# Kernel optimization log

Hardware: AMD Instinct MI355X
Metric: run time of the kernel (lower is better)

Reference implementation:

```python
import jax
import jax.numpy as jnp
from jax import lax
import numpy as np

D_MODEL = 1024
BATCH = 32
SEQ = 2048
DEPTH = 1

CTX_LEN = 256
GRID_W = 64
N_SUBLAYERS = 3
D_FF = 2816
FFN_HALF = 0.5
GLA_HEADS = 4
GLA_DK = 64
GLA_DV = 128
GLA_GATE_RANK = 16
GLA_GATE_NORMALIZER = 16.0
HGRN_HEADS = 4
HGRN_DK = 128
HGRN_DV = 128
GLA_QK = GLA_HEADS * GLA_DK
GLA_V = GLA_HEADS * GLA_DV
HGRN_K = HGRN_HEADS * HGRN_DK
HGRN_V = HGRN_HEADS * HGRN_DV
MIX_WIDTH = GLA_V + HGRN_V
IN_SPLITS = (GLA_QK, GLA_QK, GLA_V, GLA_V, GLA_GATE_RANK, GLA_GATE_RANK, HGRN_K, HGRN_K, HGRN_K, HGRN_V, HGRN_V)
IN_WIDTH = sum(IN_SPLITS)
CHUNK = 32
LN_EPS = 1e-5
NORM_EPS = 1e-6
POS_THETA = 10000.0
DN_ALPHA = (2.0 * DEPTH) ** 0.25
DN_BETA = (8.0 * DEPTH) ** -0.25


def layer_norm(x, gain=None, bias=None):
    xf = x.astype(jnp.float32)
    mu = jnp.mean(xf, axis=-1, keepdims=True)
    var = jnp.mean(jnp.square(xf - mu), axis=-1, keepdims=True)
    y = (xf - mu) * lax.rsqrt(var + LN_EPS)
    if gain is not None:
        y = y * gain.astype(jnp.float32) + bias.astype(jnp.float32)
    return y.astype(x.dtype)


def modulate(x, m, i):
    return layer_norm(x) * (1.0 + m[:, 3 * i][:, None, :]) + m[:, 3 * i + 1][:, None, :]


def residual_post_norm(x, y, gate, weight, gain, bias):
    return layer_norm(DN_ALPHA * x + weight * gate[:, None, :] * y, gain, bias)


def swiglu(h, w_in, w_out):
    gate, up = jnp.split(h @ w_in, 2, axis=-1)
    return (jax.nn.silu(gate) * up) @ w_out


def sincos_2d(rows, width, dim):
    r = jnp.repeat(jnp.arange(rows), width)
    col = jnp.tile(jnp.arange(width), rows)
    quarter = dim // 4
    omega = 1.0 / POS_THETA ** (jnp.arange(quarter, dtype=jnp.float32) / quarter)

    def emb(p):
        a = p.astype(jnp.float32)[:, None] * omega[None, :]
        return jnp.concatenate([jnp.sin(a), jnp.cos(a)], axis=-1)

    return jnp.concatenate([emb(r), emb(col)], axis=-1)


def to_heads(a, n_heads):
    b, t, _ = a.shape
    return a.reshape(b, t, n_heads, -1).transpose(0, 2, 1, 3)


def from_heads(a):
    b, h, t, d = a.shape
    return a.transpose(0, 2, 1, 3).reshape(b, t, h * d)


def chunk_gated_linear_attention(q, k, v, log_f, s0):
    bsz, nh, t, _ = q.shape
    dv = v.shape[-1]
    n_chunks = t // CHUNK

    def split(a):
        return a.astype(jnp.float32).reshape(bsz, nh, n_chunks, CHUNK, a.shape[-1]).transpose(2, 0, 1, 3, 4)

    lower_tri = jnp.tril(jnp.ones((CHUNK, CHUNK), dtype=bool))

    def step(s, blk):
        qb, kb, vb, gb = blk
        b = jnp.cumsum(gb, axis=-2)
        b_last = b[..., -1:, :]
        q_dec = qb * jnp.exp(b)
        k_inv = kb * jnp.exp(-b)
        k_tail = kb * jnp.exp(b_last - b)
        att = jnp.where(lower_tri, jnp.einsum("bhik,bhjk->bhij", q_dec, k_inv), 0.0)
        o = jnp.einsum("bhij,bhjv->bhiv", att, vb) + jnp.einsum("bhik,bhkv->bhiv", q_dec, s)
        s_new = jnp.swapaxes(jnp.exp(b_last), -1, -2) * s + jnp.einsum("bhjk,bhjv->bhkv", k_tail, vb)
        return s_new, o

    s_final, o = lax.scan(step, s0.astype(jnp.float32), (split(q), split(k), split(v), split(log_f)))
    return o.transpose(1, 2, 0, 3, 4).reshape(bsz, nh, t, dv), s_final


def bidirectional_scan(lat, ctx):
    q, k_f, k_b, v, g_f, g_b = lat
    qc, kc_f, kc_b, vc, gc_f, gc_b = ctx

    def flip(a):
        return jnp.flip(a, axis=2)

    zero = jnp.zeros(qc.shape[:2] + (qc.shape[-1], vc.shape[-1]), jnp.float32)
    oc_f, sc_f = chunk_gated_linear_attention(qc, kc_f, vc, gc_f, zero)
    oc_b, sc_b = chunk_gated_linear_attention(flip(qc), flip(kc_b), flip(vc), flip(gc_b), zero)
    o_f, _ = chunk_gated_linear_attention(q, k_f, v, g_f, sc_f)
    o_b, _ = chunk_gated_linear_attention(flip(q), flip(k_b), flip(v), flip(g_b), sc_b)
    return o_f + flip(o_b), oc_f + flip(oc_b)


def mixer_features(h, w_in, a2_f, a2_b, a_bias_f, a_bias_b, lb_f, lb_b):
    split_points = np.cumsum(IN_SPLITS)[:-1].tolist()
    (g_q, g_k, g_v, g_gate, g_lr_f, g_lr_b, r_q, r_f_f, r_f_b, r_i, r_gate) = jnp.split(h @ w_in, split_points, axis=-1)

    def gla_log_decay(lr, a2, bias):
        return to_heads(jax.nn.log_sigmoid((lr @ a2 + bias).astype(jnp.float32)) / GLA_GATE_NORMALIZER, GLA_HEADS)

    def hgrn_forget(z, lb):
        f = lb + (1.0 - lb) * jax.nn.sigmoid(z.astype(jnp.float32))
        return to_heads(jnp.log(f), HGRN_HEADS), to_heads(1.0 - f, HGRN_HEADS)

    k_gla = to_heads(g_k, GLA_HEADS)
    gla = (to_heads(g_q * GLA_DK ** -0.5, GLA_HEADS), k_gla, k_gla, to_heads(g_v, GLA_HEADS),
           gla_log_decay(g_lr_f, a2_f, a_bias_f), gla_log_decay(g_lr_b, a2_b, a_bias_b))
    logf_f, k_f = hgrn_forget(r_f_f, lb_f)
    logf_b, k_b = hgrn_forget(r_f_b, lb_b)
    hgrn = (to_heads(jax.nn.silu(r_q) * HGRN_DK ** -0.5, HGRN_HEADS), k_f, k_b, to_heads(r_i, HGRN_HEADS), logf_f, logf_b)
    return gla, hgrn, g_gate, r_gate


def gated_head_norm(o, gain, gate):
    o = o * lax.rsqrt(jnp.mean(jnp.square(o), axis=-1, keepdims=True) + NORM_EPS) * gain.astype(jnp.float32)
    return from_heads(o) * jax.nn.silu(gate.astype(jnp.float32))


def token_mixer(h, hc, with_ctx_output, w_in, a2_f, a2_b, a_bias_f, a_bias_b, lb_f, lb_b, gla_gain, hgrn_gain, w_out):
    gla, hgrn, gla_gate, hgrn_gate = mixer_features(h, w_in, a2_f, a2_b, a_bias_f, a_bias_b, lb_f, lb_b)
    gla_c, hgrn_c, gla_gate_c, hgrn_gate_c = mixer_features(hc, w_in, a2_f, a2_b, a_bias_f, a_bias_b, lb_f, lb_b)
    o_gla, oc_gla = bidirectional_scan(gla, gla_c)
    o_hgrn, oc_hgrn = bidirectional_scan(hgrn, hgrn_c)

    def project(o1, g1, o2, g2):
        merged = jnp.concatenate([gated_head_norm(o1, gla_gain, g1), gated_head_norm(o2, hgrn_gain, g2)], axis=-1)
        return merged.astype(w_out.dtype) @ w_out

    y = project(o_gla, gla_gate, o_hgrn, hgrn_gate)
    yc = project(oc_gla, gla_gate_c, oc_hgrn, hgrn_gate_c) if with_ctx_output else None
    return y, yc


def trunk_layer(x, xc, m, mc, update_ctx, ln_gain, ln_bias, ffn1_w_in, ffn1_w_out, w_mix_in,
                a2_f, a2_b, a_bias_f, a_bias_b, lb_f, lb_b, gla_gain, hgrn_gain, w_mix_out, ffn2_w_in, ffn2_w_out):
    x = residual_post_norm(x, swiglu(modulate(x, m, 0), ffn1_w_in, ffn1_w_out), m[:, 2], FFN_HALF, ln_gain[0], ln_bias[0])
    xc = residual_post_norm(xc, swiglu(modulate(xc, mc, 0), ffn1_w_in, ffn1_w_out), mc[:, 2], FFN_HALF, ln_gain[0], ln_bias[0])
    y, yc = token_mixer(modulate(x, m, 1), modulate(xc, mc, 1), update_ctx, w_mix_in, a2_f, a2_b, a_bias_f, a_bias_b,
                        lb_f, lb_b, gla_gain, hgrn_gain, w_mix_out)
    x = residual_post_norm(x, y, m[:, 5], 1.0, ln_gain[1], ln_bias[1])
    x = residual_post_norm(x, swiglu(modulate(x, m, 2), ffn2_w_in, ffn2_w_out), m[:, 8], FFN_HALF, ln_gain[2], ln_bias[2])
    if update_ctx:
        xc = residual_post_norm(xc, yc, mc[:, 5], 1.0, ln_gain[1], ln_bias[1])
        xc = residual_post_norm(xc, swiglu(modulate(xc, mc, 2), ffn2_w_in, ffn2_w_out), mc[:, 8], FFN_HALF, ln_gain[2], ln_bias[2])
    return x, xc


def setup_inputs(seed: int = 0) -> dict:
    key = jax.random.key(seed)
    ks = jax.random.split(key, 24)
    f32 = jnp.float32

    def w(k, shape, fan_in, scale=1.0):
        return jax.random.normal(k, shape, f32) * (scale * fan_in ** -0.5)

    def noise(k, shape, scale):
        return jax.random.normal(k, shape, f32) * scale

    n_mod = 3 * N_SUBLAYERS
    return {
        "x": jax.random.normal(ks[0], (BATCH, SEQ, D_MODEL), f32),
        "c": jax.random.normal(ks[1], (BATCH, D_MODEL), f32),
        "ctx": jax.random.normal(ks[2], (BATCH, CTX_LEN, D_MODEL), f32),
        "c_ctx": jax.random.normal(ks[3], (D_MODEL,), f32),
        "w_ada": w(ks[4], (DEPTH, D_MODEL, n_mod * D_MODEL), D_MODEL, 0.5),
        "b_ada": noise(ks[5], (DEPTH, n_mod * D_MODEL), 0.02),
        "ln_gain": 1.0 + noise(ks[6], (DEPTH, N_SUBLAYERS, D_MODEL), 0.05),
        "ln_bias": noise(ks[7], (DEPTH, N_SUBLAYERS, D_MODEL), 0.02),
        "ffn1_w_in": w(ks[8], (DEPTH, D_MODEL, 2 * D_FF), D_MODEL),
        "ffn1_w_out": w(ks[9], (DEPTH, D_FF, D_MODEL), D_FF, DN_BETA),
        "w_mix_in": w(ks[10], (DEPTH, D_MODEL, IN_WIDTH), D_MODEL),
        "gla_a2_fwd": w(ks[11], (DEPTH, GLA_GATE_RANK, GLA_QK), GLA_GATE_RANK),
        "gla_a2_bwd": w(ks[12], (DEPTH, GLA_GATE_RANK, GLA_QK), GLA_GATE_RANK),
        "gla_a_bias_fwd": noise(ks[13], (DEPTH, GLA_QK), 0.1),
        "gla_a_bias_bwd": noise(ks[14], (DEPTH, GLA_QK), 0.1),
        "hgrn_lb_logits": noise(ks[15], (2, DEPTH + 1, HGRN_K), 0.1),
        "gla_norm_gain": 1.0 + noise(ks[16], (DEPTH, GLA_DV), 0.05),
        "hgrn_norm_gain": 1.0 + noise(ks[17], (DEPTH, HGRN_DV), 0.05),
        "w_mix_out": w(ks[18], (DEPTH, MIX_WIDTH, D_MODEL), MIX_WIDTH, DN_BETA),
        "ffn2_w_in": w(ks[19], (DEPTH, D_MODEL, 2 * D_FF), D_MODEL),
        "ffn2_w_out": w(ks[20], (DEPTH, D_FF, D_MODEL), D_FF, DN_BETA),
    }


def reference(x, c, ctx, c_ctx, w_ada, b_ada, ln_gain, ln_bias, ffn1_w_in, ffn1_w_out, w_mix_in,
              gla_a2_fwd, gla_a2_bwd, gla_a_bias_fwd, gla_a_bias_bwd, hgrn_lb_logits,
              gla_norm_gain, hgrn_norm_gain, w_mix_out, ffn2_w_in, ffn2_w_out):
    bsz, n_tok, d = x.shape
    rows = n_tok // GRID_W
    x = x + sincos_2d(rows, GRID_W, d).astype(x.dtype)[None]
    xc = ctx
    lb = jnp.cumsum(jax.nn.softmax(hgrn_lb_logits.astype(jnp.float32), axis=1), axis=1)
    n_mod = 3 * N_SUBLAYERS
    for l in range(DEPTH):
        m = (jax.nn.silu(c) @ w_ada[l] + b_ada[l]).reshape(bsz, n_mod, d)
        mc = (jax.nn.silu(c_ctx) @ w_ada[l] + b_ada[l]).reshape(1, n_mod, d)
        x, xc = trunk_layer(x, xc, m, mc, l < DEPTH - 1, ln_gain[l], ln_bias[l], ffn1_w_in[l], ffn1_w_out[l], w_mix_in[l],
                            gla_a2_fwd[l], gla_a2_bwd[l], gla_a_bias_fwd[l], gla_a_bias_bwd[l], lb[0, l], lb[1, l],
                            gla_norm_gain[l], hgrn_norm_gain[l], w_mix_out[l], ffn2_w_in[l], ffn2_w_out[l])
    return x
```

## Files before the change

kernel.hip:

```cpp
#include <hip/hip_runtime.h>
#include <hip/hip_cooperative_groups.h>
#include <cstdio>
#include <cstdint>
namespace cg = cooperative_groups;
namespace pg8 {
#define PG8_LAS __attribute__((address_space(3)))
typedef unsigned short bf16_t;
typedef short bf16x8 __attribute__((ext_vector_type(8)));
typedef float f32x4 __attribute__((ext_vector_type(4)));
typedef unsigned u32x4 __attribute__((ext_vector_type(4)));
constexpr int BM = 256, BK = 64, HALF = 128, HTB = HALF * BK * 2  , STAGE_BYTES = 8 * HTB, NXCD = 8, WGM = 8;

__host__ __device__ __forceinline__ int lds_byte(int r, int c) { const int st = (r >> 4) * 2 + (c >> 5), rr = r & 15, cc = c & 31, ob = rr * 64 + cc * 2; return st * 1024 + (ob ^ (((ob >> 9) & 1) << 5)); }
__host__ __device__ __forceinline__ void stage_rc(int b, int& R, int& C) { const int st = b / 1024, sb = b % 1024, swz = sb ^ (((sb >> 9) & 1) << 5); R = (st >> 1) * 16 + swz / 64; C = (st & 1) * 32 + (swz % 64) / 2; }
__host__ __device__ __forceinline__ int perm32(int rho) { const int n = rho >> 4, i = rho & 15; return 8 * (i >> 2) + 4 * n + (i & 3); }

struct Unit { int pm, pn; };
struct Gemm { const bf16_t* A; const bf16_t* Bt; int M, N, K; };

struct StaticOrder {
    int nM, nN, nwg, G, c;
    __host__ __device__ void init(int M, int N, int G_, int c_) { nM = M / BM; nN = N / BM; nwg = nM * nN; G = G_; c = c_; }
    __host__ __device__ bool next(int i, Unit& u) const {
        const long L = (long)i * G + c; if (L >= nwg) return false;
        int wgid = (int)L; { const int q = nwg / NXCD, r = nwg % NXCD, xcd = wgid % NXCD, off = wgid / NXCD; wgid = (xcd < r ? xcd * (q + 1) : r * (q + 1) + (xcd - r) * q) + off; }
        const int nig = WGM * nN, gid = wgid / nig, fm = gid * WGM, gsz = (nM - fm) < WGM ? (nM - fm) : WGM;
        u.pm = fm + ((wgid % nig) % gsz); u.pn = (wgid % nig) / gsz; return true;
    }
    __device__ __forceinline__ void a_ready(const Unit&) const {}
    __device__ __forceinline__ void done(const Unit&) const {}
};

__device__ __forceinline__ unsigned cvt_pk_bf16(float lo, float hi) { unsigned r; asm volatile("v_cvt_pk_bf16_f32 %0, %1, %2" : "=v"(r) : "v"(lo), "v"(hi)); return r; }
typedef float f32x2 __attribute__((ext_vector_type(2)));
__device__ __forceinline__ float silu_f(float g) { return g * __builtin_amdgcn_rcpf(1.0f + __builtin_amdgcn_exp2f(-1.44269504089f * g)); }
struct EpiBf16Plain {
    static constexpr bool PERM = true, AFTER_DRAIN = false;
    bf16_t* O; int ldc;
    __device__ __forceinline__ void operator()(const f32x4 (&acc)[2][2][4][2], const Unit& u, int wr, int wc, int fr, int fq) const {
        const int row0 = u.pm * BM + wr * 64 + fr; const int col0 = u.pn * BM + wc * 32 + 8 * fq;
#pragma unroll
        for (int ai = 0; ai < 2; ++ai)
#pragma unroll
            for (int m = 0; m < 4; ++m) { bf16_t* rowp = O + (size_t)(row0 + ai * HALF + m * 16) * ldc + col0;
#pragma unroll
                for (int bj = 0; bj < 2; ++bj) { const f32x4 v0 = acc[ai][bj][m][0], v1 = acc[ai][bj][m][1];
                    u32x4 w; w.x = cvt_pk_bf16(v0[0], v0[1]); w.y = cvt_pk_bf16(v0[2], v0[3]); w.z = cvt_pk_bf16(v1[0], v1[1]); w.w = cvt_pk_bf16(v1[2], v1[3]);
                    *(u32x4*)(rowp + bj * HALF) = w; } }
    }
};
struct EpiSwiGLU {
    static constexpr bool PERM = true, AFTER_DRAIN = false;
    bf16_t* O; int ldc;
    __device__ __forceinline__ void operator()(const f32x4 (&acc)[2][2][4][2], const Unit& u, int wr, int wc, int fr, int fq) const {
        const int row0 = u.pm * BM + wr * 64 + fr; const int col0 = u.pn * HALF + wc * 32 + 8 * fq;
#pragma unroll
        for (int ai = 0; ai < 2; ++ai)
#pragma unroll
            for (int m = 0; m < 4; ++m) { bf16_t* rowp = O + (size_t)(row0 + ai * HALF + m * 16) * ldc + col0;
                const f32x4 g0 = acc[ai][0][m][0], g1 = acc[ai][0][m][1], u0 = acc[ai][1][m][0], u1 = acc[ai][1][m][1];
                u32x4 w;
                w.x = cvt_pk_bf16(silu_f(g0[0]) * u0[0], silu_f(g0[1]) * u0[1]); w.y = cvt_pk_bf16(silu_f(g0[2]) * u0[2], silu_f(g0[3]) * u0[3]);
                w.z = cvt_pk_bf16(silu_f(g1[0]) * u1[0], silu_f(g1[1]) * u1[1]); w.w = cvt_pk_bf16(silu_f(g1[2]) * u1[2], silu_f(g1[3]) * u1[3]);
                *(u32x4*)rowp = w; }
    }
};
struct EpiResid {
    static constexpr bool PERM = false, AFTER_DRAIN = false;
    float* Xlat; float* Xctx; const float* mtab; int gate_idx; float w; float alpha;
    __device__ __forceinline__ void operator()(const f32x4 (&acc)[2][2][4][2], const Unit& u, int wr, int wc, int fr, int fq) const {
        const bool lat = u.pm < 256; const int b = lat ? (u.pm >> 3) : 32;
        const float* g = mtab + ((size_t)b * 9 + gate_idx) * 1024;
        float* X = lat ? Xlat + (size_t)u.pm * BM * 1024 : Xctx + (size_t)(u.pm - 256) * BM * 1024;
        const int col0 = u.pn * BM + wc * 32 + 4 * fq;
#pragma unroll
        for (int bj = 0; bj < 2; ++bj)
#pragma unroll
            for (int n = 0; n < 2; ++n) { const int col = col0 + bj * HALF + n * 16; f32x4 gv = *(const f32x4*)(g + col); gv = gv * w;
#pragma unroll
                for (int ai = 0; ai < 2; ++ai)
#pragma unroll
// ... 169 lines not shown
    for (int i = 0; i < 32; ++i) { const int kk = 2 * i + (lane >> 5); scr[kk * 33 + (lane & 31)] = W[(size_t)(k0 + kk) * N + n0 + (lane & 31)]; }
    LDS_WAIT(); asm volatile("" ::: "memory");
    const int c = lane & 7;
#pragma unroll
    for (int j = 0; j < 4; ++j) { const int n = (lane >> 3) + 8 * j; const LAS float* s = scr + (8 * c) * 33 + n;
        u32x4 o; o.x = pk2(s[0 * 33], s[1 * 33]); o.y = pk2(s[2 * 33], s[3 * 33]); o.z = pk2(s[4 * 33], s[5 * 33]); o.w = pk2(s[6 * 33], s[7 * 33]);
        *(u32x4*)(WT + (size_t)(r0 + n) * K + k0 + 8 * c) = o; }
    LDS_WAIT(); asm volatile("" ::: "memory");
}
__device__ __forceinline__ void p0_prologue(const Args& a, LAS unsigned char* lds) {
    const int tid = threadIdx.x, lane = tid & 63, wave = tid >> 6;
    const int G = gridDim.x, gw = blockIdx.x * 8 + wave, NGW = G * 8;
    unsigned char* ws = a.ws;
    {
        LAS float* scr = (LAS float*)(lds + wave * 16384);
        constexpr int I_IN = (D / 64) * (2 * DFF / 32), I_OUT = (DFF / 64) * (D / 32), I_MIX = (D / 64) * (4128 / 32), I_MO = (D / 64) * (D / 32);
        constexpr int NITEMS = 2 * I_IN + 2 * I_OUT + I_MIX + I_MO;
        for (int it = gw; it < NITEMS; it += NGW) {
            int r = it;
            if (r < I_IN) { p0_transpose_item(a.ffn1_w_in, D, 2 * DFF, (bf16*)(ws + WS_W1IN), 1, scr, r, lane); continue; } r -= I_IN;
            if (r < I_IN) { p0_transpose_item(a.ffn2_w_in, D, 2 * DFF, (bf16*)(ws + WS_W2IN), 1, scr, r, lane); continue; } r -= I_IN;
            if (r < I_OUT) { p0_transpose_item(a.ffn1_w_out, DFF, D, (bf16*)(ws + WS_W1OUT), 0, scr, r, lane); continue; } r -= I_OUT;
            if (r < I_OUT) { p0_transpose_item(a.ffn2_w_out, DFF, D, (bf16*)(ws + WS_W2OUT), 0, scr, r, lane); continue; } r -= I_OUT;
            if (r < I_MIX) { p0_transpose_item(a.w_mix_in, D, 4128, (bf16*)(ws + WS_WMIX), 2, scr, r, lane); continue; } r -= I_MIX;
            p0_transpose_item(a.w_mix_out, D, D, (bf16*)(ws + WS_WMO), 0, scr, r, lane);
        }
        u32x4* z = (u32x4*)((bf16*)(ws + WS_WMIX) + (size_t)4128 * D);
        for (int i = blockIdx.x * 512 + tid; i < 224 * D / 8; i += G * 512) z[i] = (u32x4){0u, 0u, 0u, 0u};
        float* tab = (float*)(ws + WS_TAB);
        for (int i = blockIdx.x * 512 + tid; i < 64 * 256; i += G * 512) { const int p = i >> 8, q = i & 255;
            const float omega = 1.0f / powf(10000.0f, (float)q * (1.0f / 256.0f)); const float ang = (float)p * omega;
            tab[p * 512 + q] = sinf(ang); tab[p * 512 + 256 + q] = cosf(ang); }
    }
    __syncthreads();
    for (int item = blockIdx.x; item < 9216 / 64; item += G) {
        LAS float* sc = (LAS float*)lds;
        for (int i = tid; i < 33 * 1024; i += 512) { const float v = i < 32 * 1024 ? a.c[i] : a.c_ctx[i - 32 * 1024]; sc[i] = v / (1.0f + __expf(-v)); }
        __syncthreads();
        float acc[33];
#pragma unroll
        for (int b = 0; b < 33; ++b) acc[b] = 0.f;
        const int n = item * 64 + lane;
        for (int k = wave * 128; k < wave * 128 + 128; ++k) { const float wv = a.w_ada[(size_t)k * 9216 + n];
#pragma unroll
            for (int b = 0; b < 33; ++b) acc[b] += sc[b * 1024 + k] * wv; }
        __syncthreads();
        LAS float* red = (LAS float*)lds;
#pragma unroll
        for (int b = 0; b < 33; ++b) red[(wave * 33 + b) * 64 + lane] = acc[b];
        __syncthreads();
        float* mt = (float*)(ws + WS_M);
        for (int i = tid; i < 33 * 64; i += 512) { const int b = i >> 6, l = i & 63; float s = 0.f;
#pragma unroll
            for (int w = 0; w < 8; ++w) s += red[(w * 33 + b) * 64 + l];
            mt[(size_t)b * 9216 + item * 64 + l] = s + a.b_ada[item * 64 + l]; }
        __syncthreads();
    }
}

template <int MODE>
__device__ __forceinline__ void ln_pass(const Args& a, int sub, int li, int nrows) {
    const int tid = threadIdx.x, lane = tid & 63, wave = tid >> 6;
    const int gw = blockIdx.x * 8 + wave, NGW = gridDim.x * 8;
    const float* mt = (const float*)(a.ws + WS_M);
    const float* tab = (const float*)(a.ws + WS_TAB);
    float* xc = (float*)(a.ws + WS_XC);
// ... 10 lines not shown
                v[0] += *((const f32x4*)tr + lane); v[1] += *((const f32x4*)tr + lane + 64); v[2] += *((const f32x4*)tcl + lane); v[3] += *((const f32x4*)tcl + lane + 64); }
#pragma unroll
            for (int j = 0; j < 4; ++j) *((f32x4*)Xrow + lane + 64 * j) = v[j];
        } else {
            float s = 0.f;
#pragma unroll
            for (int j = 0; j < 4; ++j) { v[j] = *((const f32x4*)Xrow + lane + 64 * j); s += (v[j].x + v[j].y) + (v[j].z + v[j].w); }
            const float mean = wave_sum(s) * (1.f / D); float s2 = 0.f;
#pragma unroll
            for (int j = 0; j < 4; ++j) { v[j] = v[j] - mean; s2 += (v[j].x * v[j].x + v[j].y * v[j].y) + (v[j].z * v[j].z + v[j].w * v[j].w); }
            const float rstd = 1.f / sqrtf(wave_sum(s2) * (1.f / D) + LN_EPS);
            const float* gn = a.ln_gain + li * D; const float* bs = a.ln_bias + li * D;
#pragma unroll
            for (int j = 0; j < 4; ++j) { const f32x4 g4 = *((const f32x4*)gn + lane + 64 * j), b4 = *((const f32x4*)bs + lane + 64 * j); v[j] = v[j] * rstd * g4 + b4; *((f32x4*)Xrow + lane + 64 * j) = v[j]; }
        }
        if (MODE != 2) {
            float s = 0.f;
#pragma unroll
            for (int j = 0; j < 4; ++j) s += (v[j].x + v[j].y) + (v[j].z + v[j].w);
            const float mean = wave_sum(s) * (1.f / D); float s2 = 0.f;
#pragma unroll
            for (int j = 0; j < 4; ++j) { v[j] = v[j] - mean; s2 += (v[j].x * v[j].x + v[j].y * v[j].y) + (v[j].z * v[j].z + v[j].w * v[j].w); }
            const float rstd = 1.f / sqrtf(wave_sum(s2) * (1.f / D) + LN_EPS);
            const float* m0 = mt + ((size_t)b * 9 + 3 * sub) * D; const float* m1 = m0 + D;
            u32x2* o8 = (u32x2*)(H + (size_t)r * D) + lane;
#pragma unroll
            for (int j = 0; j < 4; ++j) { const f32x4 s4 = *((const f32x4*)m0 + lane + 64 * j), t4 = *((const f32x4*)m1 + lane + 64 * j);
                const f32x4 h = v[j] * rstd * (s4 + 1.0f) + t4; u32x2 w; w.x = pk2(h.x, h.y); w.y = pk2(h.z, h.w); o8[64 * j] = w; }
        }
    }
}
__device__ __forceinline__ float silu_q(float g) { return g * __builtin_amdgcn_rcpf(1.0f + __expf(-g)); }

#define MFMA32(a_, b_, c_) __builtin_amdgcn_mfma_f32_32x32x16_bf16((a_), (b_), (c_), 0, 0, 0)
typedef float f32x2_t __attribute__((ext_vector_type(2)));
typedef __bf16 bf16x2_t __attribute__((ext_vector_type(2)));
__device__ __forceinline__ unsigned cvtpk(float lo, float hi) { f32x2_t v = {lo, hi}; bf16x2_t b = __builtin_convertvector(v, bf16x2_t); return __builtin_bit_cast(unsigned, b); }
__device__ __forceinline__ bf16x8 pack8(const f32x16& x, int s) {
    u32x4 p; p.x = cvtpk(x[8 * s], x[8 * s + 1]); p.y = cvtpk(x[8 * s + 2], x[8 * s + 3]); p.z = cvtpk(x[8 * s + 4], x[8 * s + 5]); p.w = cvtpk(x[8 * s + 6], x[8 * s + 7]);
    return __builtin_bit_cast(bf16x8, p);
}
__device__ __forceinline__ int scan_base(int s, int dir, int b) {
    if (s < 8) return MLAT + b * TC + 32 * (dir ? 7 - s : s);
    return b * T + 32 * (dir ? 63 - (s - 8) : s - 8);
}
template <int DK>
__device__ __forceinline__ void scan_item(const Args& a, LAS unsigned char* lds, const int b, const int head) {
    constexpr bool HGR = (DK == 128);
    constexpr int TPT = DK / 8, NG = 32 / TPT, QS = DK + 8, TS = 40;
    constexpr int OFF_QD = 0, OFF_KI = OFF_QD + 32 * QS * 2, OFF_KT = OFF_KI + 32 * QS * 2, OFF_VT = OFF_KT + DK * TS * 2, OFF_DEC = OFF_VT + 128 * TS * 2,
                  OFF_CS = OFF_DEC + DK * 4, OFF_SSQ = OFF_CS + NG * DK * 4, DIRB = 40960;
    static_assert(OFF_SSQ + 512 <= DIRB, "scan LDS map");
    const int tid = threadIdx.x, lane = tid & 63, wave = tid >> 6, dir = wave >> 2, dvq = wave & 3, gt = tid & 255;
    const int l31 = lane & 31, h = lane >> 5;
    LAS unsigned char* L = lds + dir * DIRB;
    LAS bf16* QD = (LAS bf16*)(L + OFF_QD); LAS bf16* KI = (LAS bf16*)(L + OFF_KI); LAS bf16* KT = (LAS bf16*)(L + OFF_KT); LAS bf16* VT = (LAS bf16*)(L + OFF_VT);
    LAS float* DEC = (LAS float*)(L + OFF_DEC); LAS float* CS = (LAS float*)(L + OFF_CS); LAS float* SSQ = (LAS float*)(L + OFF_SSQ);
    const bf16* F = (const bf16*)(a.ws + WS_FEAT);
    bf16* OB = (bf16*)(a.ws + WS_OB); bf16* MG = (bf16*)(a.ws + WS_H);
    const int c = gt % DK, tg = gt / DK;
    const int vn = gt & 127, vth = gt >> 7;
    float lbv = 0.f, abias = 0.f; float a2c[16];
#pragma unroll
    for (int r = 0; r < 16; ++r) a2c[r] = 0.f;
    if (HGR) { const float* lg = a.lb_logits + dir * 1024 + head * 128 + c; lbv = 1.0f / (1.0f + __expf(lg[512] - lg[0])); }
    else { const float* a2 = dir ? a.a2_b : a.a2_f;
#pragma unroll
        for (int r = 0; r < 16; ++r) a2c[r] = a2[r * 256 + head * 64 + c];
        abias = (dir ? a.abias_b : a.abias_f)[head * 64 + c]; }
    const int qcol = HGR ? HQ + head * 128 + c : GQ + head * 64 + c;
    const int kcol = HGR ? (dir ? HFB : HFF) + head * 128 + c : GK + head * 64 + c;
    const int vcol = (HGR ? HI : GV) + head * 128 + vn;
    const int lrcol = dir ? LRB : LRF;
    const int gcol = (HGR ? HG : GG) + head * 128;
    const int mcol = (HGR ? 512 : 0) + head * 128;
    const float* gain = HGR ? a.hgrn_gain : a.gla_gain;
    const float qscale = HGR ? 0.08838834764831845f : 0.125f;

    f32x16 S[DK / 32];
#pragma unroll
    for (int t = 0; t < DK / 32; ++t)
#pragma unroll
        for (int r = 0; r < 16; ++r) S[t][r] = 0.f;

    unsigned short rq[TPT], rk[TPT], rv[16];
#define SCAN_LOAD(s_) do { const int base_ = scan_base((s_), dir, b); \
        _Pragma("unroll") for (int i = 0; i < TPT; ++i) { const int ti = tg * TPT + i; const size_t row = (size_t)(base_ + (dir ? 31 - ti : ti)); \
            rq[i] = F[row * FW + qcol]; rk[i] = F[row * FW + kcol]; } \
        _Pragma("unroll") for (int i = 0; i < 16; ++i) { const int ti = 16 * vth + i; const size_t row = (size_t)(base_ + (dir ? 31 - ti : ti)); rv[i] = F[row * FW + vcol]; } } while (0)
    SCAN_LOAD(0);
    for (int s = 0; s < 72; ++s) {
        const bool is_out = s >= 8, second = s >= 40;
        const int base = scan_base(s, dir, b);
        float bl[TPT], qv[TPT], kv[TPT]; float run = 0.f;
#pragma unroll
        for (int i = 0; i < TPT; ++i) {
            float q = bf2f(rq[i]), g, k;
            if (HGR) { const float zf = bf2f(rk[i]); const float sg = __builtin_amdgcn_rcpf(1.0f + __expf(-zf)); const float f = lbv + (1.0f - lbv) * sg; g = __logf(f); k = 1.0f - f; q = silu_q(q) * qscale; }
            else { float z = abias; const int ti = tg * TPT + i; const size_t row = (size_t)(base + (dir ? 31 - ti : ti));
                u32x4 rl[2]; rl[0] = *(const u32x4*)(F + row * FW + lrcol); rl[1] = *(const u32x4*)(F + row * FW + lrcol + 8);
#pragma unroll
                for (int w = 0; w < 4; ++w) { const unsigned u0 = rl[w >> 1][(w & 1) * 2], u1 = rl[w >> 1][(w & 1) * 2 + 1];
                    z += __builtin_bit_cast(float, u0 << 16) * a2c[4 * w] + __builtin_bit_cast(float, u0 & 0xffff0000u) * a2c[4 * w + 1]
                       + __builtin_bit_cast(float, u1 << 16) * a2c[4 * w + 2] + __builtin_bit_cast(float, u1 & 0xffff0000u) * a2c[4 * w + 3]; }
                g = (fminf(z, 0.f) - __logf(1.0f + __expf(-fabsf(z)))) * 0.0625f; k = bf2f(rk[i]); q = q * qscale; }
            run += g; bl[i] = run; qv[i] = q; kv[i] = k;
        }
        CS[tg * DK + c] = run;
        { u32x4 w0, w1;
          w0.x = rv[0] | ((unsigned)rv[1] << 16); w0.y = rv[2] | ((unsigned)rv[3] << 16); w0.z = rv[4] | ((unsigned)rv[5] << 16); w0.w = rv[6] | ((unsigned)rv[7] << 16);
          w1.x = rv[8] | ((unsigned)rv[9] << 16); w1.y = rv[10] | ((unsigned)rv[11] << 16); w1.z = rv[12] | ((unsigned)rv[13] << 16); w1.w = rv[14] | ((unsigned)rv[15] << 16);
          *(LAS u32x4*)(VT + vn * TS + 16 * vth) = w0; *(LAS u32x4*)(VT + vn * TS + 16 * vth + 8) = w1; }
        __syncthreads();
        float prefix = 0.f, btot = 0.f;
#pragma unroll
        for (int t = 0; t < NG; ++t) { const float v = CS[t * DK + c]; btot += v; if (t < tg) prefix += v; }
        const float dec = __expf(btot);
        unsigned ktp[TPT / 2];
#pragma unroll
        for (int i = 0; i < TPT; i += 2) {
            const float e0 = __expf(prefix + bl[i]), e1 = __expf(prefix + bl[i + 1]);
            const float ki0 = kv[i] * __builtin_amdgcn_rcpf(e0), ki1 = kv[i + 1] * __builtin_amdgcn_rcpf(e1);
            if (is_out) { const int ti = tg * TPT + i;
                QD[ti * QS + c] = (bf16)f2bf(qv[i] * e0); QD[(ti + 1) * QS + c] = (bf16)f2bf(qv[i + 1] * e1);
                KI[ti * QS + c] = (bf16)f2bf(ki0); KI[(ti + 1) * QS + c] = (bf16)f2bf(ki1); }
            ktp[i >> 1] = cvtpk(ki0 * dec, ki1 * dec);
        }
#pragma unroll
        for (int i = 0; i < TPT / 8; ++i) { u32x4 w; w.x = ktp[4 * i]; w.y = ktp[4 * i + 1]; w.z = ktp[4 * i + 2]; w.w = ktp[4 * i + 3]; *(LAS u32x4*)(KT + c * TS + tg * TPT + 8 * i) = w; }
        if (tg == 0) DEC[c] = dec;
        if (s + 1 < 72) SCAN_LOAD(s + 1);
        __syncthreads();
        f32x16 OT;
#pragma unroll
        for (int r = 0; r < 16; ++r) OT[r] = 0.f;
        if (is_out) {
            f32x16 accT;
#pragma unroll
            for (int r = 0; r < 16; ++r) accT[r] = 0.f;
#pragma unroll
            for (int s2 = 0; s2 < DK / 16; ++s2) {
                const bf16x8 ka = *(const LAS bf16x8*)(KI + l31 * QS + 16 * s2 + 8 * h);
                const bf16x8 qb = *(const LAS bf16x8*)(QD + l31 * QS + 16 * s2 + 8 * h);
                accT = MFMA32(ka, qb, accT);
            }
#pragma unroll
            for (int r = 0; r < 16; ++r) { const int j = (r & 3) + 8 * (r >> 2) + 4 * h; if (j > l31) accT[r] = 0.f; }
#pragma unroll
            for (int u = 0; u < 2; ++u) {
                const bf16x8 ab = pack8(accT, u);
                const s16x4 lo = *(const LAS s16x4*)(VT + (32 * dvq + l31) * TS + 16 * u + 4 * h);
                const s16x4 hi = *(const LAS s16x4*)(VT + (32 * dvq + l31) * TS + 16 * u + 8 + 4 * h);
                const bf16x8 va = __builtin_shufflevector(lo, hi, 0, 1, 2, 3, 4, 5, 6, 7);
                OT = MFMA32(va, ab, OT);
            }
#pragma unroll
            for (int t = 0; t < DK / 32; ++t)
#pragma unroll
                for (int u = 0; u < 2; ++u) {
                    const bf16x8 sa = pack8(S[t], u);
                    const s16x4 lo = *(const LAS s16x4*)(QD + l31 * QS + 32 * t + 16 * u + 4 * h);
                    const s16x4 hi = *(const LAS s16x4*)(QD + l31 * QS + 32 * t + 16 * u + 8 + 4 * h);
                    const bf16x8 qb = __builtin_shufflevector(lo, hi, 0, 1, 2, 3, 4, 5, 6, 7);
                    OT = MFMA32(sa, qb, OT);
                }
        }
#pragma unroll
        for (int t = 0; t < DK / 32; ++t) {
#pragma unroll
            for (int g4 = 0; g4 < 4; ++g4) { const f32x4 d4 = *(const LAS f32x4*)(DEC + 32 * t + 8 * g4 + 4 * h);
                S[t][4 * g4] *= d4.x; S[t][4 * g4 + 1] *= d4.y; S[t][4 * g4 + 2] *= d4.z; S[t][4 * g4 + 3] *= d4.w; }
#pragma unroll
            for (int u = 0; u < 2; ++u) {
                const bf16x8 ka = *(const LAS bf16x8*)(KT + (32 * t + l31) * TS + 16 * u + 8 * h);
                const bf16x8 vb = *(const LAS bf16x8*)(VT + (32 * dvq + l31) * TS + 16 * u + 8 * h);
                S[t] = MFMA32(ka, vb, S[t]);
            }
        }
        if (is_out) {
            const size_t row = (size_t)(base + (dir ? 31 - l31 : l31));
            if (!second) {
#pragma unroll
                for (int g4 = 0; g4 < 4; ++g4) { u32x2 w; w.x = cvtpk(OT[4 * g4], OT[4 * g4 + 1]); w.y = cvtpk(OT[4 * g4 + 2], OT[4 * g4 + 3]);
                    *(u32x2*)(OB + row * D + mcol + 32 * dvq + 8 * g4 + 4 * h) = w; }
            } else {
                float ss = 0.f;
#pragma unroll
                for (int g4 = 0; g4 < 4; ++g4) { const u32x2 w = *(const u32x2*)(OB + row * D + mcol + 32 * dvq + 8 * g4 + 4 * h);
                    OT[4 * g4] += __builtin_bit_cast(float, w.x << 16); OT[4 * g4 + 1] += __builtin_bit_cast(float, w.x & 0xffff0000u);
                    OT[4 * g4 + 2] += __builtin_bit_cast(float, w.y << 16); OT[4 * g4 + 3] += __builtin_bit_cast(float, w.y & 0xffff0000u); }
#pragma unroll
                for (int r = 0; r < 16; ++r) ss += OT[r] * OT[r];
                ss += __shfl_xor(ss, 32);
                if (h == 0) SSQ[dvq * 32 + l31] = ss;
                __syncthreads();
                const float tot = (SSQ[l31] + SSQ[32 + l31]) + (SSQ[64 + l31] + SSQ[96 + l31]);
                const float rs = 1.0f / sqrtf(tot * (1.0f / 128.0f) + NORM_EPS);
#pragma unroll
                for (int g4 = 0; g4 < 4; ++g4) { const int vc = 32 * dvq + 8 * g4 + 4 * h;
                    const u32x2 gw = *(const u32x2*)(F + row * FW + gcol + vc); const f32x4 gn = *(const f32x4*)(gain + vc);
                    const float y0 = OT[4 * g4] * rs * gn.x * silu_q(__builtin_bit_cast(float, gw.x << 16)), y1 = OT[4 * g4 + 1] * rs * gn.y * silu_q(__builtin_bit_cast(float, gw.x & 0xffff0000u));
                    const float y2 = OT[4 * g4 + 2] * rs * gn.z * silu_q(__builtin_bit_cast(float, gw.y << 16)), y3 = OT[4 * g4 + 3] * rs * gn.w * silu_q(__builtin_bit_cast(float, gw.y & 0xffff0000u));
                    u32x2 w; w.x = cvtpk(y0, y1); w.y = cvtpk(y2, y3);
                    *(u32x2*)(MG + row * D + mcol + vc) = w; }
            }
        }
        __syncthreads();
    }
#undef SCAN_LOAD
}

__global__ void __launch_bounds__(512, 2) mega(Args a) {
    extern __shared__ __attribute__((aligned(16))) unsigned char lds_raw[];
    LAS unsigned char* lds = (LAS unsigned char*)lds_raw;
    cg::grid_group grid = cg::this_grid();
    unsigned char* ws = a.ws;
    const int lo = a.ph_lo, hi = a.ph_hi;
#define IN(k) (lo <= (k) && (k) < hi)
#define SEAM(k) do { if (IN(k) && IN((k) + 1)) grid.sync(); } while (0)
    float* xc = (float*)(ws + WS_XC); const float* mt = (const float*)(ws + WS_M);
    pg8::bf16_t* H = (pg8::bf16_t*)(ws + WS_H); pg8::bf16_t* HID = (pg8::bf16_t*)(ws + WS_FEAT); pg8::bf16_t* FEAT = (pg8::bf16_t*)(ws + WS_FEAT);
    const int G = gridDim.x, cu = blockIdx.x;

    if (IN(0)) p0_prologue(a, lds);
    SEAM(0);
    if (IN(1)) ln_pass<0>(a, 0, 0, MALL);
    SEAM(1);
    if (IN(2)) { pg8::Gemm g{H, (const pg8::bf16_t*)(ws + WS_W1IN), MALL, 2 * DFF, D}; pg8::StaticOrder S; S.init(MALL, 2 * DFF, G, cu);
        pg8::EpiSwiGLU E{HID, DFF}; pg8::gemm_phase<pg8::EpiSwiGLU, pg8::StaticOrder, true, true>(lds, g, S, E); }
    SEAM(2);
    if (IN(3)) { pg8::Gemm g{HID, (const pg8::bf16_t*)(ws + WS_W1OUT), MALL, D, DFF}; pg8::StaticOrder S; S.init(MALL, D, G, cu);
        pg8::EpiResid E{a.out, xc, mt, 2, 0.5f, DN_ALPHA}; pg8::gemm_phase<pg8::EpiResid, pg8::StaticOrder, true, true>(lds, g, S, E); }
    SEAM(3);
    if (IN(4)) ln_pass<1>(a, 1, 0, MALL);
    SEAM(4);
    if (IN(5)) { pg8::Gemm g{H, (const pg8::bf16_t*)(ws + WS_WMIX), MALL, FW, D}; pg8::StaticOrder S; S.init(MALL, FW, G, cu);
        pg8::EpiBf16Plain E{FEAT, FW}; pg8::gemm_phase<pg8::EpiBf16Plain, pg8::StaticOrder, true, true>(lds, g, S, E); }
    SEAM(5);
    if (IN(6)) {
        if (cu < 256) { const int item = cu; const int b = item >> 3, grp = (item >> 2) & 1, head = item & 3;
            if (grp) scan_item<128>(a, lds, b, head); else scan_item<64>(a, lds, b, head); }
    }
    SEAM(6);
    if (IN(7)) { pg8::Gemm g{H, (const pg8::bf16_t*)(ws + WS_WMO), MLAT, D, D}; pg8::StaticOrder S; S.init(MLAT, D, G, cu);
        pg8::EpiResid E{a.out, xc, mt, 5, 1.0f, DN_ALPHA}; pg8::gemm_phase<pg8::EpiResid, pg8::StaticOrder, true, true>(lds, g, S, E); }
    SEAM(7);
    if (IN(8)) ln_pass<1>(a, 2, 1, MLAT);
    SEAM(8);
    if (IN(9)) { pg8::Gemm g{H, (const pg8::bf16_t*)(ws + WS_W2IN), MLAT, 2 * DFF, D}; pg8::StaticOrder S; S.init(MLAT, 2 * DFF, G, cu);
        pg8::EpiSwiGLU E{HID, DFF}; pg8::gemm_phase<pg8::EpiSwiGLU, pg8::StaticOrder, true, true>(lds, g, S, E); }
    SEAM(9);
    if (IN(10)) { pg8::Gemm g{HID, (const pg8::bf16_t*)(ws + WS_W2OUT), MLAT, D, DFF}; pg8::StaticOrder S; S.init(MLAT, D, G, cu);
        pg8::EpiResid E{a.out, xc, mt, 8, 0.5f, DN_ALPHA}; pg8::gemm_phase<pg8::EpiResid, pg8::StaticOrder, true, true>(lds, g, S, E); }
    SEAM(10);
    if (IN(11)) ln_pass<2>(a, 0, 2, MLAT);
#undef IN
#undef SEAM
}

extern "C" void kernel_launch(void* const* d_in, const int* in_sizes, int n_in, void* d_out, int out_size, void* d_ws, size_t ws_size, hipStream_t stream) {
    static int grid = 0;
    if (grid == 0) {
        if (n_in != 21 || out_size != MLAT * D || ws_size < WS_END) { fprintf(stderr, "kernel_launch: unexpected shapes: n_in %d out %d ws %zu (need %zu)\n", n_in, out_size, ws_size, (size_t)WS_END); grid = -1; return; }
        int dev = 0, cus = 0, per_cu = 0;
        (void)hipGetDevice(&dev); (void)hipDeviceGetAttribute(&cus, hipDeviceAttributeMultiprocessorCount, dev);
        (void)hipFuncSetAttribute((const void*)mega, hipFuncAttributeMaxDynamicSharedMemorySize, LDS_BYTES);
        (void)hipOccupancyMaxActiveBlocksPerMultiprocessor(&per_cu, (const void*)mega, 512, LDS_BYTES);
        (void)hipGetLastError();
        grid = cus > 0 ? cus : 256; if (grid < 256) fprintf(stderr, "kernel_launch: this kernel needs >= 256 CUs (scan phase: one item per workgroup)\n");
        if (per_cu < 1) fprintf(stderr, "kernel_launch: occupancy query reports %d blocks per CU\n", per_cu);
// ... 11 lines not shown
```

Measured before the change: 4.575 ms.

## Fuse feature activations into mix GEMM epilogue and blocked layout for scan

```diff
diff --git a/kernel.hip b/kernel.hip
--- a/kernel.hip
+++ b/kernel.hip
@@ -47,6 +47,49 @@
                 for (int bj = 0; bj < 2; ++bj) { const f32x4 v0 = acc[ai][bj][m][0], v1 = acc[ai][bj][m][1];
                     u32x4 w; w.x = cvt_pk_bf16(v0[0], v0[1]); w.y = cvt_pk_bf16(v0[2], v0[3]); w.z = cvt_pk_bf16(v1[0], v1[1]); w.w = cvt_pk_bf16(v1[2], v1[3]);
                     *(u32x4*)(rowp + bj * HALF) = w; } }
+    }
+};
+struct EpiBf16Blk {
+    static constexpr bool PERM = true, AFTER_DRAIN = false;
+    bf16_t* O; int Mrows;
+    __device__ __forceinline__ void operator()(const f32x4 (&acc)[2][2][4][2], const Unit& u, int wr, int wc, int fr, int fq) const {
+        const int row0 = u.pm * BM + wr * 64 + fr; const int col0 = wc * 32 + 8 * fq;
+#pragma unroll
+        for (int ai = 0; ai < 2; ++ai)
+#pragma unroll
+            for (int m = 0; m < 4; ++m) {
+#pragma unroll
+                for (int bj = 0; bj < 2; ++bj) { const f32x4 v0 = acc[ai][bj][m][0], v1 = acc[ai][bj][m][1];
+                    u32x4 w; w.x = cvt_pk_bf16(v0[0], v0[1]); w.y = cvt_pk_bf16(v0[2], v0[3]); w.z = cvt_pk_bf16(v1[0], v1[1]); w.w = cvt_pk_bf16(v1[2], v1[3]);
+                    *(u32x4*)(O + ((size_t)(2 * u.pn + bj) * Mrows + (row0 + ai * HALF + m * 16)) * 128 + col0) = w; } }
+    }
+};
+struct EpiFeat {
+    static constexpr bool PERM = true, AFTER_DRAIN = false;
+    bf16_t* O; int Mrows; const float* oml;
+    __device__ __forceinline__ void operator()(const f32x4 (&acc)[2][2][4][2], const Unit& u, int wr, int wc, int fr, int fq) const {
+        const int row0 = u.pm * BM + wr * 64 + fr; const int col0 = wc * 32 + 8 * fq; const int pn = u.pn;
+        const int mode = pn == 0 ? 1 : ((pn == 6 || pn == 7) ? 2 : ((pn >= 8 && pn <= 11) ? 3 : ((pn == 4 || pn == 5 || pn == 14 || pn == 15) ? 4 : 0)));
+        const float* omp = oml + (pn >= 10 ? 512 : 0) + (pn & 1) * 256 + col0;
+#pragma unroll
+        for (int ai = 0; ai < 2; ++ai)
+#pragma unroll
+            for (int m = 0; m < 4; ++m) {
+#pragma unroll
+                for (int bj = 0; bj < 2; ++bj) { f32x4 v0 = acc[ai][bj][m][0], v1 = acc[ai][bj][m][1];
+                    if (mode == 1) { v0 = v0 * 0.125f; v1 = v1 * 0.125f; }
+                    else if (mode == 2) {
+#pragma unroll
+                        for (int e = 0; e < 4; ++e) { v0[e] = silu_f(v0[e]) * 0.08838834764831845f; v1[e] = silu_f(v1[e]) * 0.08838834764831845f; } }
+                    else if (mode == 4) {
+#pragma unroll
+                        for (int e = 0; e < 4; ++e) { v0[e] = silu_f(v0[e]); v1[e] = silu_f(v1[e]); } }
+                    else if (mode == 3) { const f32x4 o0 = *(const f32x4*)(omp + bj * HALF), o1 = *(const f32x4*)(omp + bj * HALF + 4);
+#pragma unroll
+                        for (int e = 0; e < 4; ++e) { v0[e] = o0[e] * __builtin_amdgcn_rcpf(1.0f + __builtin_amdgcn_exp2f(1.44269504089f * v0[e]));
+                                                      v1[e] = o1[e] * __builtin_amdgcn_rcpf(1.0f + __builtin_amdgcn_exp2f(1.44269504089f * v1[e])); } }
+                    u32x4 w; w.x = cvt_pk_bf16(v0[0], v0[1]); w.y = cvt_pk_bf16(v0[2], v0[3]); w.z = cvt_pk_bf16(v1[0], v1[1]); w.w = cvt_pk_bf16(v1[2], v1[3]);
+                    *(u32x4*)(O + ((size_t)(2 * pn + bj) * Mrows + (row0 + ai * HALF + m * 16)) * 128 + col0) = w; } }
     }
 };
 struct EpiSwiGLU {
@@ -282,6 +325,11 @@
             const float omega = 1.0f / powf(10000.0f, (float)q * (1.0f / 256.0f)); const float ang = (float)p * omega;
             tab[p * 512 + q] = sinf(ang); tab[p * 512 + 256 + q] = cosf(ang); }
     }
+    {
+        float* oml = (float*)(ws + WS_TAB + 256 * 1024);
+        for (int i = blockIdx.x * 512 + tid; i < 1024; i += G * 512) { const int dr = i >> 9, k = i & 511; const float l0 = a.lb_logits[dr * 1024 + k], l1 = a.lb_logits[dr * 1024 + 512 + k];
+            oml[i] = 1.0f - 1.0f / (1.0f + expf(l1 - l0)); }
+    }
     __syncthreads();
     for (int item = blockIdx.x; item < 9216 / 64; item += G) {
         LAS float* sc = (LAS float*)lds;
@@ -358,6 +406,7 @@
 }
 __device__ __forceinline__ float silu_q(float g) { return g * __builtin_amdgcn_rcpf(1.0f + __expf(-g)); }
 
+#define BAR_LDS() do { asm volatile("s_waitcnt lgkmcnt(0)" ::: "memory"); __builtin_amdgcn_s_barrier(); asm volatile("" ::: "memory"); } while (0)
 #define MFMA32(a_, b_, c_) __builtin_amdgcn_mfma_f32_32x32x16_bf16((a_), (b_), (c_), 0, 0, 0)
 typedef float f32x2_t __attribute__((ext_vector_type(2)));
 typedef __bf16 bf16x2_t __attribute__((ext_vector_type(2)));
@@ -370,18 +419,22 @@
     if (s < 8) return MLAT + b * TC + 32 * (dir ? 7 - s : s);
     return b * T + 32 * (dir ? 63 - (s - 8) : s - 8);
 }
+__device__ __forceinline__ const bf16* fptr(const bf16* F, int col, size_t row) { return F + ((size_t)(col >> 7) * MALL + row) * 128 + (col & 127); }
 template <int DK>
 __device__ __forceinline__ void scan_item(const Args& a, LAS unsigned char* lds, const int b, const int head) {
     constexpr bool HGR = (DK == 128);
     constexpr int TPT = DK / 8, NG = 32 / TPT, QS = DK + 8, TS = 40;
+    constexpr int VS = 136;
     constexpr int OFF_QD = 0, OFF_KI = OFF_QD + 32 * QS * 2, OFF_KT = OFF_KI + 32 * QS * 2, OFF_VT = OFF_KT + DK * TS * 2, OFF_DEC = OFF_VT + 128 * TS * 2,
-                  OFF_CS = OFF_DEC + DK * 4, OFF_SSQ = OFF_CS + NG * DK * 4, DIRB = 40960;
-    static_assert(OFF_SSQ + 512 <= DIRB, "scan LDS map");
+                  OFF_CS = OFF_DEC + DK * 4, OFF_SSQ = OFF_CS + NG * DK * 4, OFF_RQ = OFF_SSQ + 512, OFF_RK = OFF_RQ + 32 * QS * 2, OFF_RV = OFF_RK + 32 * QS * 2,
+                  OFF_RL = OFF_RV + 32 * VS * 2, DIRB = 67584;
+    static_assert(OFF_RL + 32 * 16 * 2 <= DIRB && 2 * DIRB <= LDS_BYTES, "scan LDS map");
     const int tid = threadIdx.x, lane = tid & 63, wave = tid >> 6, dir = wave >> 2, dvq = wave & 3, gt = tid & 255;
     const int l31 = lane & 31, h = lane >> 5;
     LAS unsigned char* L = lds + dir * DIRB;
     LAS bf16* QD = (LAS bf16*)(L + OFF_QD); LAS bf16* KI = (LAS bf16*)(L + OFF_KI); LAS bf16* KT = (LAS bf16*)(L + OFF_KT); LAS bf16* VT = (LAS bf16*)(L + OFF_VT);
     LAS float* DEC = (LAS float*)(L + OFF_DEC); LAS float* CS = (LAS float*)(L + OFF_CS); LAS float* SSQ = (LAS float*)(L + OFF_SSQ);
+    LAS bf16* RQ = (LAS bf16*)(L + OFF_RQ); LAS bf16* RK = (LAS bf16*)(L + OFF_RK); LAS bf16* RV = (LAS bf16*)(L + OFF_RV); LAS bf16* RL = (LAS bf16*)(L + OFF_RL);
     const bf16* F = (const bf16*)(a.ws + WS_FEAT);
     bf16* OB = (bf16*)(a.ws + WS_OB); bf16* MG = (bf16*)(a.ws + WS_H);
     const int c = gt % DK, tg = gt / DK;
@@ -394,69 +447,94 @@
 #pragma unroll
         for (int r = 0; r < 16; ++r) a2c[r] = a2[r * 256 + head * 64 + c];
         abias = (dir ? a.abias_b : a.abias_f)[head * 64 + c]; }
-    const int qcol = HGR ? HQ + head * 128 + c : GQ + head * 64 + c;
-    const int kcol = HGR ? (dir ? HFB : HFF) + head * 128 + c : GK + head * 64 + c;
-    const int vcol = (HGR ? HI : GV) + head * 128 + vn;
+    const int qcol0 = HGR ? HQ + head * 128 : GQ + head * 64;
+    const int kcol0 = HGR ? (dir ? HFB : HFF) + head * 128 : GK + head * 64;
+    const int vcol0 = (HGR ? HI : GV) + head * 128;
     const int lrcol = dir ? LRB : LRF;
     const int gcol = (HGR ? HG : GG) + head * 128;
     const int mcol = (HGR ? 512 : 0) + head * 128;
     const float* gain = HGR ? a.hgrn_gain : a.gla_gain;
     const float qscale = HGR ? 0.08838834764831845f : 0.125f;
 
+    f32x4 gnv[4];
+#pragma unroll
+    for (int g4 = 0; g4 < 4; ++g4) gnv[g4] = *(const f32x4*)(gain + 32 * dvq + 8 * g4 + 4 * h);
     f32x16 S[DK / 32];
 #pragma unroll
     for (int t = 0; t < DK / 32; ++t)
 #pragma unroll
         for (int r = 0; r < 16; ++r) S[t][r] = 0.f;
 
-    unsigned short rq[TPT], rk[TPT], rv[16];
+    constexpr int NVQ = DK / 64, VPR = DK / 8;
+    u32x4 Rq[NVQ], Rk[NVQ], Rv[2], Rl = (u32x4){0u, 0u, 0u, 0u};
 #define SCAN_LOAD(s_) do { const int base_ = scan_base((s_), dir, b); \
-        _Pragma("unroll") for (int i = 0; i < TPT; ++i) { const int ti = tg * TPT + i; const size_t row = (size_t)(base_ + (dir ? 31 - ti : ti)); \
-            rq[i] = F[row * FW + qcol]; rk[i] = F[row * FW + kcol]; } \
-        _Pragma("unroll") for (int i = 0; i < 16; ++i) { const int ti = 16 * vth + i; const size_t row = (size_t)(base_ + (dir ? 31 - ti : ti)); rv[i] = F[row * FW + vcol]; } } while (0)
+        _Pragma("unroll") for (int i = 0; i < NVQ; ++i) { const int vid = gt + 256 * i, ti = vid / VPR, cv = vid % VPR; const size_t row = (size_t)(base_ + (dir ? 31 - ti : ti)); \
+            Rq[i] = *(const u32x4*)fptr(F, qcol0 + 8 * cv, row); Rk[i] = *(const u32x4*)fptr(F, kcol0 + 8 * cv, row); } \
+        _Pragma("unroll") for (int i = 0; i < 2; ++i) { const int vid = gt + 256 * i, ti = vid >> 4, cv = vid & 15; const size_t row = (size_t)(base_ + (dir ? 31 - ti : ti)); \
+            Rv[i] = *(const u32x4*)fptr(F, vcol0 + 8 * cv, row); } \
+        if (!HGR && gt < 64) { const int ti = gt >> 1; const size_t row = (size_t)(base_ + (dir ? 31 - ti : ti)); Rl = *(const u32x4*)fptr(F, lrcol + 8 * (gt & 1), row); } } while (0)
+#define SCAN_STORE_RAW() do { \
+        _Pragma("unroll") for (int i = 0; i < NVQ; ++i) { const int vid = gt + 256 * i, ti = vid / VPR, cv = vid % VPR; *(LAS u32x4*)(RQ + ti * QS + 8 * cv) = Rq[i]; *(LAS u32x4*)(RK + ti * QS + 8 * cv) = Rk[i]; } \
+        _Pragma("unroll") for (int i = 0; i < 2; ++i) { const int vid = gt + 256 * i, ti = vid >> 4, cv = vid & 15; *(LAS u32x4*)(RV + ti * VS + 8 * cv) = Rv[i]; } \
+        if (!HGR && gt < 64) *(LAS u32x4*)(RL + (gt >> 1) * 16 + 8 * (gt & 1)) = Rl; } while (0)
     SCAN_LOAD(0);
+    SCAN_STORE_RAW();
+    __syncthreads();
     for (int s = 0; s < 72; ++s) {
         const bool is_out = s >= 8, second = s >= 40;
         const int base = scan_base(s, dir, b);
-        float bl[TPT], qv[TPT], kv[TPT]; float run = 0.f;
+        const size_t orow = (size_t)(base + (dir ? 31 - l31 : l31));
+        u32x2 pob[4], pgt[4];
+#pragma unroll
+        for (int g4 = 0; g4 < 4; ++g4) { pob[g4] = (u32x2){0u, 0u}; pgt[g4] = (u32x2){0u, 0u}; }
+        if (is_out && second) {
+#pragma unroll
+            for (int g4 = 0; g4 < 4; ++g4) { const int vc = 32 * dvq + 8 * g4 + 4 * h;
+                pob[g4] = *(const u32x2*)(OB + ((size_t)(mcol >> 7) * MLAT + orow) * 128 + vc); pgt[g4] = *(const u32x2*)fptr(F, gcol + vc, orow); }
+        }
+        if (s + 1 < 72) SCAN_LOAD(s + 1);
+        float bl[TPT], qv[TPT], kv[TPT]; float run = HGR ? 1.f : 0.f;
 #pragma unroll
         for (int i = 0; i < TPT; ++i) {
-            float q = bf2f(rq[i]), g, k;
-            if (HGR) { const float zf = bf2f(rk[i]); const float sg = __builtin_amdgcn_rcpf(1.0f + __expf(-zf)); const float f = lbv + (1.0f - lbv) * sg; g = __logf(f); k = 1.0f - f; q = silu_q(q) * qscale; }
-            else { float z = abias; const int ti = tg * TPT + i; const size_t row = (size_t)(base + (dir ? 31 - ti : ti));
-                u32x4 rl[2]; rl[0] = *(const u32x4*)(F + row * FW + lrcol); rl[1] = *(const u32x4*)(F + row * FW + lrcol + 8);
+            const int ti = tg * TPT + i;
+            const float q = bf2f(RQ[ti * QS + c]), k = bf2f(RK[ti * QS + c]);
+            if (HGR) { run *= (1.0f - k); }
+            else { float z = abias;
+                u32x4 rl[2]; rl[0] = *(const LAS u32x4*)(RL + ti * 16); rl[1] = *(const LAS u32x4*)(RL + ti * 16 + 8);
 #pragma unroll
                 for (int w = 0; w < 4; ++w) { const unsigned u0 = rl[w >> 1][(w & 1) * 2], u1 = rl[w >> 1][(w & 1) * 2 + 1];
                     z += __builtin_bit_cast(float, u0 << 16) * a2c[4 * w] + __builtin_bit_cast(float, u0 & 0xffff0000u) * a2c[4 * w + 1]
                        + __builtin_bit_cast(float, u1 << 16) * a2c[4 * w + 2] + __builtin_bit_cast(float, u1 & 0xffff0000u) * a2c[4 * w + 3]; }
-                g = (fminf(z, 0.f) - __logf(1.0f + __expf(-fabsf(z)))) * 0.0625f; k = bf2f(rk[i]); q = q * qscale; }
-            run += g; bl[i] = run; qv[i] = q; kv[i] = k;
+                run += (fminf(z, 0.f) - __logf(1.0f + __expf(-fabsf(z)))) * 0.0625f; }
+            bl[i] = run; qv[i] = q; kv[i] = k;
         }
         CS[tg * DK + c] = run;
-        { u32x4 w0, w1;
+        { u32x4 w0, w1; unsigned short rv[16];
+#pragma unroll
+          for (int i = 0; i < 16; ++i) rv[i] = RV[(16 * vth + i) * VS + vn];
           w0.x = rv[0] | ((unsigned)rv[1] << 16); w0.y = rv[2] | ((unsigned)rv[3] << 16); w0.z = rv[4] | ((unsigned)rv[5] << 16); w0.w = rv[6] | ((unsigned)rv[7] << 16);
           w1.x = rv[8] | ((unsigned)rv[9] << 16); w1.y = rv[10] | ((unsigned)rv[11] << 16); w1.z = rv[12] | ((unsigned)rv[13] << 16); w1.w = rv[14] | ((unsigned)rv[15] << 16);
           *(LAS u32x4*)(VT + vn * TS + 16 * vth) = w0; *(LAS u32x4*)(VT + vn * TS + 16 * vth + 8) = w1; }
-        __syncthreads();
-        float prefix = 0.f, btot = 0.f;
-#pragma unroll
-        for (int t = 0; t < NG; ++t) { const float v = CS[t * DK + c]; btot += v; if (t < tg) prefix += v; }
-        const float dec = __expf(btot);
+        BAR_LDS();
+        float prefix = HGR ? 1.f : 0.f, btot = HGR ? 1.f : 0.f;
+#pragma unroll
+        for (int t = 0; t < NG; ++t) { const float v = CS[t * DK + c]; if (HGR) { btot *= v; if (t < tg) prefix *= v; } else { btot += v; if (t < tg) prefix += v; } }
+        const float dec = HGR ? btot : __expf(btot);
         unsigned ktp[TPT / 2];
 #pragma unroll
         for (int i = 0; i < TPT; i += 2) {
-            const float e0 = __expf(prefix + bl[i]), e1 = __expf(prefix + bl[i + 1]);
+            const float e0 = HGR ? prefix * bl[i] : __expf(prefix + bl[i]), e1 = HGR ? prefix * bl[i + 1] : __expf(prefix + bl[i + 1]);
             const float ki0 = kv[i] * __builtin_amdgcn_rcpf(e0), ki1 = kv[i + 1] * __builtin_amdgcn_rcpf(e1);
             if (is_out) { const int ti = tg * TPT + i;
-                QD[ti * QS + c] = (bf16)f2bf(qv[i] * e0); QD[(ti + 1) * QS + c] = (bf16)f2bf(qv[i + 1] * e1);
-                KI[ti * QS + c] = (bf16)f2bf(ki0); KI[(ti + 1) * QS + c] = (bf16)f2bf(ki1); }
+                const unsigned wq = cvtpk(qv[i] * e0, qv[i + 1] * e1), wk = cvtpk(ki0, ki1);
+                QD[ti * QS + c] = (bf16)(wq & 0xffffu); QD[(ti + 1) * QS + c] = (bf16)(wq >> 16);
+                KI[ti * QS + c] = (bf16)(wk & 0xffffu); KI[(ti + 1) * QS + c] = (bf16)(wk >> 16); }
             ktp[i >> 1] = cvtpk(ki0 * dec, ki1 * dec);
         }
 #pragma unroll
         for (int i = 0; i < TPT / 8; ++i) { u32x4 w; w.x = ktp[4 * i]; w.y = ktp[4 * i + 1]; w.z = ktp[4 * i + 2]; w.w = ktp[4 * i + 3]; *(LAS u32x4*)(KT + c * TS + tg * TPT + 8 * i) = w; }
         if (tg == 0) DEC[c] = dec;
-        if (s + 1 < 72) SCAN_LOAD(s + 1);
-        __syncthreads();
+        BAR_LDS();
         f32x16 OT;
 #pragma unroll
         for (int r = 0; r < 16; ++r) OT[r] = 0.f;
@@ -504,36 +582,38 @@
             }
         }
         if (is_out) {
-            const size_t row = (size_t)(base + (dir ? 31 - l31 : l31));
+            const size_t row = orow;
             if (!second) {
 #pragma unroll
                 for (int g4 = 0; g4 < 4; ++g4) { u32x2 w; w.x = cvtpk(OT[4 * g4], OT[4 * g4 + 1]); w.y = cvtpk(OT[4 * g4 + 2], OT[4 * g4 + 3]);
-                    *(u32x2*)(OB + row * D + mcol + 32 * dvq + 8 * g4 + 4 * h) = w; }
+                    *(u32x2*)(OB + ((size_t)(mcol >> 7) * MLAT + row) * 128 + 32 * dvq + 8 * g4 + 4 * h) = w; }
             } else {
                 float ss = 0.f;
 #pragma unroll
-                for (int g4 = 0; g4 < 4; ++g4) { const u32x2 w = *(const u32x2*)(OB + row * D + mcol + 32 * dvq + 8 * g4 + 4 * h);
+                for (int g4 = 0; g4 < 4; ++g4) { const u32x2 w = pob[g4];
                     OT[4 * g4] += __builtin_bit_cast(float, w.x << 16); OT[4 * g4 + 1] += __builtin_bit_cast(float, w.x & 0xffff0000u);
                     OT[4 * g4 + 2] += __builtin_bit_cast(float, w.y << 16); OT[4 * g4 + 3] += __builtin_bit_cast(float, w.y & 0xffff0000u); }
 #pragma unroll
                 for (int r = 0; r < 16; ++r) ss += OT[r] * OT[r];
                 ss += __shfl_xor(ss, 32);
                 if (h == 0) SSQ[dvq * 32 + l31] = ss;
-                __syncthreads();
+                BAR_LDS();
                 const float tot = (SSQ[l31] + SSQ[32 + l31]) + (SSQ[64 + l31] + SSQ[96 + l31]);
                 const float rs = 1.0f / sqrtf(tot * (1.0f / 128.0f) + NORM_EPS);
 #pragma unroll
                 for (int g4 = 0; g4 < 4; ++g4) { const int vc = 32 * dvq + 8 * g4 + 4 * h;
-                    const u32x2 gw = *(const u32x2*)(F + row * FW + gcol + vc); const f32x4 gn = *(const f32x4*)(gain + vc);
-                    const float y0 = OT[4 * g4] * rs * gn.x * silu_q(__builtin_bit_cast(float, gw.x << 16)), y1 = OT[4 * g4 + 1] * rs * gn.y * silu_q(__builtin_bit_cast(float, gw.x & 0xffff0000u));
-                    const float y2 = OT[4 * g4 + 2] * rs * gn.z * silu_q(__builtin_bit_cast(float, gw.y << 16)), y3 = OT[4 * g4 + 3] * rs * gn.w * silu_q(__builtin_bit_cast(float, gw.y & 0xffff0000u));
+                    const u32x2 gw = pgt[g4]; const f32x4 gn = gnv[g4];
+                    const float y0 = OT[4 * g4] * rs * gn.x * __builtin_bit_cast(float, gw.x << 16), y1 = OT[4 * g4 + 1] * rs * gn.y * __builtin_bit_cast(float, gw.x & 0xffff0000u);
+                    const float y2 = OT[4 * g4 + 2] * rs * gn.z * __builtin_bit_cast(float, gw.y << 16), y3 = OT[4 * g4 + 3] * rs * gn.w * __builtin_bit_cast(float, gw.y & 0xffff0000u);
                     u32x2 w; w.x = cvtpk(y0, y1); w.y = cvtpk(y2, y3);
                     *(u32x2*)(MG + row * D + mcol + vc) = w; }
             }
         }
+        if (s + 1 < 72) SCAN_STORE_RAW();
         __syncthreads();
     }
 #undef SCAN_LOAD
+#undef SCAN_STORE_RAW
 }
 
 __global__ void __launch_bounds__(512, 2) mega(Args a) {
@@ -561,7 +641,7 @@
     if (IN(4)) ln_pass<1>(a, 1, 0, MALL);
     SEAM(4);
     if (IN(5)) { pg8::Gemm g{H, (const pg8::bf16_t*)(ws + WS_WMIX), MALL, FW, D}; pg8::StaticOrder S; S.init(MALL, FW, G, cu);
-        pg8::EpiBf16Plain E{FEAT, FW}; pg8::gemm_phase<pg8::EpiBf16Plain, pg8::StaticOrder, true, true>(lds, g, S, E); }
+        pg8::EpiFeat E{FEAT, MALL, (const float*)(ws + WS_TAB + 256 * 1024)}; pg8::gemm_phase<pg8::EpiFeat, pg8::StaticOrder, true, true>(lds, g, S, E); }
     SEAM(5);
     if (IN(6)) {
         if (cu < 256) { const int item = cu; const int b = item >> 3, grp = (item >> 2) & 1, head = item & 3;
```

Result: faster. 4.389 ms (-4.1%).
